# Kernel optimization log

Hardware: AMD Instinct MI355X
Metric: run time of the kernel (lower is better)

Reference implementation:

```python
import math
import jax, jax.numpy as jnp
from jax import lax
import numpy as np

D_MODEL = 1024
BATCH = 8
SEQ = 4096
DEPTH = 4
DEC_BATCH = 2
DEC_SEQ = 16384

N_META = 16
GRID_W = 64
EPS = 1e-6
NEG = -1e30
S5_WIDTH = 256
S5_GROUP = 16
S5_GROUPS = S5_WIDTH // S5_GROUP
S5_STATE = 64
NA_HEADS = 8
NA_HEAD_DIM = 64
NA_WIDTH = NA_HEADS * NA_HEAD_DIM
NA_ROWS = 8
NA_COLS = 16
NA_QBLOCK = 16
NA_KBLOCK = NA_QBLOCK + NA_COLS
HG_HEADS = 4
HG_DK = 64
HG_DV = 64
HG_WIDTH = HG_HEADS * HG_DK
HG_CHUNK = 64
FFN_HIDDEN = -(-8 * D_MODEL // (3 * 256)) * 256
IN_SIZES = [S5_WIDTH, NA_WIDTH, NA_WIDTH, NA_WIDTH, HG_WIDTH, HG_WIDTH, HG_WIDTH, HG_WIDTH, HG_WIDTH, D_MODEL, D_MODEL, D_MODEL]
IN_WIDTH = sum(IN_SIZES)


def rms_norm(x, g):
    xf = x.astype(jnp.float32)
    y = xf * lax.rsqrt(jnp.mean(xf * xf, axis=-1, keepdims=True) + EPS)
    return (y * g.astype(jnp.float32)).astype(x.dtype)


def s5_scan_dir(u, a_re, a_im, log_dt, b_re, b_im, c_re, c_im, reverse):
    dt = jnp.exp(log_dt)[:, None]
    mag = jnp.exp(a_re * dt)
    lbar_re = mag * jnp.cos(a_im * dt)
    lbar_im = mag * jnp.sin(a_im * dt)
    den = a_re * a_re + a_im * a_im
    nr = lbar_re - 1.0
    ni = lbar_im
    z_re = (nr * a_re + ni * a_im) / den
    z_im = (ni * a_re - nr * a_im) / den
    bbar_re = z_re[..., None] * b_re - z_im[..., None] * b_im
    bbar_im = z_re[..., None] * b_im + z_im[..., None] * b_re
    bu_re = jnp.einsum('blgc,gpc->blgp', u, bbar_re)
    bu_im = jnp.einsum('blgc,gpc->blgp', u, bbar_im)
    lr = jnp.broadcast_to(lbar_re, bu_re.shape)
    li = jnp.broadcast_to(lbar_im, bu_re.shape)

    def combine(e1, e2):
        a1r, a1i, b1r, b1i = e1
        a2r, a2i, b2r, b2i = e2
        return (a1r * a2r - a1i * a2i, a1r * a2i + a1i * a2r,
                a2r * b1r - a2i * b1i + b2r, a2r * b1i + a2i * b1r + b2i)

    _, _, xr, xi = lax.associative_scan(combine, (lr, li, bu_re, bu_im), axis=1, reverse=reverse)
    return jnp.einsum('blgp,gcp->blgc', xr, c_re) - jnp.einsum('blgp,gcp->blgc', xi, c_im)


def s5_mixer(u, a_re, a_im, log_dt, b_re, b_im, c_re, c_im, d_skip, w_glu):
    f32 = jnp.float32
    bsz, L, _ = u.shape
    uf = u.astype(f32)
    ug = uf.reshape(bsz, L, S5_GROUPS, S5_GROUP)
    y = (s5_scan_dir(ug, a_re[0].astype(f32), a_im[0].astype(f32), log_dt[0].astype(f32), b_re[0].astype(f32),
                     b_im[0].astype(f32), c_re[0].astype(f32), c_im[0].astype(f32), False)
         + s5_scan_dir(ug, a_re[1].astype(f32), a_im[1].astype(f32), log_dt[1].astype(f32), b_re[1].astype(f32),
                       b_im[1].astype(f32), c_re[1].astype(f32), c_im[1].astype(f32), True))
    y = y.reshape(bsz, L, S5_WIDTH) + d_skip.astype(f32) * uf
    y = jax.nn.gelu(y)
    y = y * jax.nn.sigmoid(y @ w_glu.astype(f32))
    return y.astype(u.dtype)


def neighborhood_attention(q, k, v, rpb):
    bsz, L, _ = q.shape
    n_tok = L - N_META
    rows = n_tok // GRID_W
    kr = min(NA_ROWS, rows)
    scale = NA_HEAD_DIM ** -0.5
    q = q.reshape(bsz, L, NA_HEADS, NA_HEAD_DIM) * scale
    k = k.reshape(bsz, L, NA_HEADS, NA_HEAD_DIM)
    v = v.reshape(bsz, L, NA_HEADS, NA_HEAD_DIM)
    qm, km, vm = q[:, :N_META], k[:, :N_META], v[:, :N_META]
    sm = jnp.einsum('bqhd,bkhd->bhqk', qm, km).astype(jnp.float32)
    om = jnp.einsum('bhqk,bkhd->bqhd', jax.nn.softmax(sm, axis=-1).astype(v.dtype), vm)
    grid = lambda t: t[:, N_META:].reshape(bsz, rows, GRID_W, NA_HEADS, NA_HEAD_DIM)
    qg, kg, vg = grid(q), grid(k), grid(v)
    ncb = GRID_W // NA_QBLOCK
    qcols = np.arange(GRID_W).reshape(ncb, NA_QBLOCK)
    ks = np.clip(np.arange(ncb) * NA_QBLOCK - NA_COLS // 2, 0, GRID_W - NA_KBLOCK)
    kcols = ks[:, None] + np.arange(NA_KBLOCK)
    wstart = np.clip(qcols - NA_COLS // 2, 0, GRID_W - NA_COLS)
    colmask = (kcols[:, None, :] >= wstart[..., None]) & (kcols[:, None, :] < wstart[..., None] + NA_COLS)
    dcol = np.clip(kcols[:, None, :] - qcols[..., None], -(NA_COLS - 1), NA_COLS - 1) + NA_COLS - 1
    mask = np.broadcast_to(colmask[:, :, None, :], (ncb, NA_QBLOCK, kr, NA_KBLOCK)).reshape(ncb, NA_QBLOCK, kr * NA_KBLOCK)
    rpb = rpb.astype(jnp.float32)

    def row_fn(args):
        r, q_row = args
        rs = jnp.clip(r - NA_ROWS // 2, 0, rows - kr)
        k_strip = lax.dynamic_slice_in_dim(kg, rs, kr, axis=1)
        v_strip = lax.dynamic_slice_in_dim(vg, rs, kr, axis=1)
        k_blk = k_strip[:, :, kcols].transpose(0, 2, 1, 3, 4, 5).reshape(bsz, ncb, kr * NA_KBLOCK, NA_HEADS, NA_HEAD_DIM)
        v_blk = v_strip[:, :, kcols].transpose(0, 2, 1, 3, 4, 5).reshape(bsz, ncb, kr * NA_KBLOCK, NA_HEADS, NA_HEAD_DIM)
        q_blk = q_row.reshape(bsz, ncb, NA_QBLOCK, NA_HEADS, NA_HEAD_DIM)
        drow = rs + jnp.arange(kr) - r + NA_ROWS - 1
        bias = rpb[:, drow][:, :, dcol]
        bias = bias.transpose(0, 2, 3, 1, 4).reshape(NA_HEADS, ncb, NA_QBLOCK, kr * NA_KBLOCK)
        s_loc = jnp.einsum('bnqhd,bnkhd->bhnqk', q_blk, k_blk).astype(jnp.float32) + bias
        s_loc = jnp.where(mask, s_loc, NEG)
        s_meta = jnp.einsum('bnqhd,bmhd->bhnqm', q_blk, km).astype(jnp.float32)
        p = jax.nn.softmax(jnp.concatenate([s_meta, s_loc], axis=-1), axis=-1).astype(v.dtype)
        o = (jnp.einsum('bhnqm,bmhd->bnqhd', p[..., :N_META], vm)
             + jnp.einsum('bhnqk,bnkhd->bnqhd', p[..., N_META:], v_blk))
        return o.reshape(bsz, GRID_W, NA_HEADS, NA_HEAD_DIM)

    og = lax.map(row_fn, (jnp.arange(rows), qg.transpose(1, 0, 2, 3, 4)))
    og = og.transpose(1, 0, 2, 3, 4).reshape(bsz, n_tok, NA_WIDTH)
    return jnp.concatenate([om.reshape(bsz, N_META, NA_WIDTH), og], axis=1)


def chunk_recurrence(q, k, v, g):
    bsz, Lp, nh, dk = q.shape
    dv = v.shape[-1]
    nc = Lp // HG_CHUNK
    to_chunks = lambda t: t.reshape(bsz, nc, HG_CHUNK, nh, t.shape[-1]).transpose(1, 0, 3, 2, 4)
    tri = np.tril(np.ones((HG_CHUNK, HG_CHUNK), dtype=bool))[:, :, None]

    def step(S, xs):
        qc, kc, vc, gc = xs
        b = jnp.cumsum(gc, axis=2)
        o_inter = jnp.einsum('bhcd,bhde->bhce', qc * jnp.exp(b), S)
        diff = b[:, :, :, None, :] - b[:, :, None, :, :]
        decay = jnp.where(tri, jnp.exp(jnp.where(tri, diff, 0.0)), 0.0)
        att = jnp.einsum('bhid,bhjd,bhijd->bhij', qc, kc, decay)
        o_intra = jnp.einsum('bhij,bhje->bhie', att, vc)
        b_last = b[:, :, -1:, :]
        S = jnp.exp(b_last[:, :, 0, :, None]) * S + jnp.einsum('bhjd,bhje->bhde', kc * jnp.exp(b_last - b), vc)
        return S, o_inter + o_intra

    S0 = jnp.zeros((bsz, nh, dk, dv), jnp.float32)
    _, o = lax.scan(step, S0, (to_chunks(q), to_chunks(k), to_chunks(v), to_chunks(g)))
    return o.transpose(1, 0, 3, 2, 4).reshape(bsz, Lp, nh, dv)


def hgrn2_mixer(q, f_fwd, f_bwd, i, g_out, lb, onorm_g):
    f32 = jnp.float32
    bsz, L, _ = q.shape
    pad = HG_CHUNK - N_META
    heads = lambda t: jnp.pad(t.astype(f32), ((0, 0), (pad, 0), (0, 0))).reshape(bsz, L + pad, HG_HEADS, -1)
    qh = heads(jax.nn.silu(q.astype(f32)))
    vh = heads(i)
    lb = lb.astype(f32)

    def gates(f):
        ff = f.astype(f32)
        fg = lb + (1.0 - lb) * jax.nn.sigmoid(ff)
        log_f = jnp.log(fg)
        kk = (1.0 - lb) * jax.nn.sigmoid(-ff)
        return heads(kk), heads(log_f)

    kf, gf = gates(f_fwd)
    kb, gb = gates(f_bwd)
    flip = lambda t: jnp.flip(t, axis=1)
    o = chunk_recurrence(qh, kf, vh, gf) + flip(chunk_recurrence(flip(qh), flip(kb), flip(vh), flip(gb)))
    o = o[:, pad:]
    o = o * lax.rsqrt(jnp.mean(o * o, axis=-1, keepdims=True) + EPS) * onorm_g.astype(f32)
    o = o.reshape(bsz, L, HG_WIDTH) * jax.nn.silu(g_out.astype(f32))
    return o.astype(q.dtype)


def hybrid_layer(h, lb, norm1_g, w_in, s5_a_re, s5_a_im, s5_log_dt, s5_b_re, s5_b_im, s5_c_re, s5_c_im,
                 s5_d, s5_w_glu, na_rpb, hg_onorm_g, w_up_a, w_up_b, w_up_c, w_o, norm2_g,
                 w_ffn_gate, w_ffn_up, w_ffn_down):
    xn = rms_norm(h, norm1_g)
    z = xn @ w_in
    (u_a, q_b, k_b, v_b, q_c, f_cf, f_cb, i_c, g_c, gt_a, gt_b, gt_c) = jnp.split(
        z, list(np.cumsum(IN_SIZES)[:-1]), axis=-1)
    y_a = s5_mixer(u_a, s5_a_re, s5_a_im, s5_log_dt, s5_b_re, s5_b_im, s5_c_re, s5_c_im, s5_d, s5_w_glu) @ w_up_a
    y_b = neighborhood_attention(q_b, k_b, v_b, na_rpb) @ w_up_b
    y_c = hgrn2_mixer(q_c, f_cf, f_cb, i_c, g_c, lb, hg_onorm_g) @ w_up_c
    mix = jax.nn.sigmoid(gt_a) * y_a + jax.nn.sigmoid(gt_b) * y_b + jax.nn.sigmoid(gt_c) * y_c
    h = h + mix @ w_o
    hn = rms_norm(h, norm2_g)
    h = h + (jax.nn.silu(hn @ w_ffn_gate) * (hn @ w_ffn_up)) @ w_ffn_down
    return h


def trunk(x, lbs, meta_tokens, norm1_g, w_in, s5_a_re, s5_a_im, s5_log_dt, s5_b_re, s5_b_im, s5_c_re, s5_c_im,
          s5_d, s5_w_glu, na_rpb, hg_onorm_g, w_up_a, w_up_b, w_up_c, w_o, norm2_g,
          w_ffn_gate, w_ffn_up, w_ffn_down, final_norm_g):
    bsz = x.shape[0]
    meta = jnp.broadcast_to(meta_tokens[None].astype(x.dtype), (bsz, N_META, D_MODEL))
    h = jnp.concatenate([meta, x], axis=1)
    for l in range(DEPTH):
        h = hybrid_layer(h, lbs[l], norm1_g[l], w_in[l], s5_a_re[l], s5_a_im[l], s5_log_dt[l], s5_b_re[l],
                         s5_b_im[l], s5_c_re[l], s5_c_im[l], s5_d[l], s5_w_glu[l], na_rpb[l], hg_onorm_g[l],
                         w_up_a[l], w_up_b[l], w_up_c[l], w_o[l], norm2_g[l],
                         w_ffn_gate[l], w_ffn_up[l], w_ffn_down[l])
    h = rms_norm(h, final_norm_g)
# ... rest of the reference not shown
```

## Files before the change

kernel.hip:

```cpp
#include <hip/hip_runtime.h>
#include <hip/hip_cooperative_groups.h>
#include <cstdio>
#include <cstdint>
namespace cg = cooperative_groups;

#define LAS __attribute__((address_space(3)))
typedef unsigned short bf16_t;
typedef short bf16x8 __attribute__((ext_vector_type(8)));
typedef float f32x4 __attribute__((ext_vector_type(4)));
typedef unsigned u32x4 __attribute__((ext_vector_type(4)));
typedef unsigned u32x2 __attribute__((ext_vector_type(2)));

#define WAVE_SYNC() asm volatile("s_waitcnt lgkmcnt(0)" ::: "memory")
__device__ __forceinline__ int opaque_tid() { int t = threadIdx.x; asm volatile("" : "+v"(t)); return t; }

__device__ __forceinline__ unsigned f2bf(float f) { unsigned u = __builtin_bit_cast(unsigned, f); return (u + 0x7fffu + ((u >> 16) & 1u)) >> 16; }
__device__ __forceinline__ unsigned pk2(float lo, float hi) { return f2bf(lo) | (f2bf(hi) << 16); }
__device__ __forceinline__ float bf2f(bf16_t b) { return __builtin_bit_cast(float, (unsigned)b << 16); }
__device__ __forceinline__ float bflo(unsigned w) { return __builtin_bit_cast(float, w << 16); }
__device__ __forceinline__ float bfhi(unsigned w) { return __builtin_bit_cast(float, w & 0xffff0000u); }
__device__ __forceinline__ float sigm(float x) { return 1.f / (1.f + __expf(-x)); }
__device__ __forceinline__ float gelu_tanh(float y) { const float a = 0.7978845608028654f * (y + 0.044715f * y * y * y); const float th = 1.f - 2.f / (__expf(2.f * a) + 1.f); return 0.5f * y * (1.f + th); }
__device__ __forceinline__ u32x4 pack8(f32x4 a, f32x4 b) { u32x4 w; w.x = pk2(a[0], a[1]); w.y = pk2(a[2], a[3]); w.z = pk2(b[0], b[1]); w.w = pk2(b[2], b[3]); return w; }
__device__ __forceinline__ float wave_sum(float v) {
// ... 87 lines not shown
        if (!has_next) break;
#pragma unroll
        for (int a = 0; a < 2; ++a)
#pragma unroll
            for (int b = 0; b < 2; ++b)
#pragma unroll
                for (int m = 0; m < 4; ++m)
#pragma unroll
                    for (int n = 0; n < 2; ++n) acc[a][b][m][n] = (f32x4){0.f, 0.f, 0.f, 0.f};
        cur = nxt; cA = nA; cB = nB; ++ui;
        if (wr == 1) PG8_BAR;
    }
    PG8_WAIT_V(0);
    PG8_BAR;
#undef PG8_SA
#undef PG8_SB
#undef PG8_STAGE
#undef PG8_LDA
#undef PG8_LDB
#undef PG8_MMA
#undef PG8_WAIT_V
#undef PG8_WAIT_L
#undef PG8_BAR
#undef PG8_SCHED
}

__device__ __forceinline__ float row_rstd(const float* ssq, int row) {
    const f32x4 s0 = *(const f32x4*)(ssq + (size_t)row * 4);
    const float ss = (s0[0] + s0[1]) + (s0[2] + s0[3]);
    return rsqrtf(ss * (1.0f / 1024.0f) + 1e-6f);
}
struct EpiZ {
    bf16_t* z; const float* ssq; bf16_t* vt; int vt_ld;
    __device__ __forceinline__ void operator()(const f32x4 (&acc)[2][2][4][2], const Unit& u, int wr, int wc, int fr, int fq) const {
        const int row0 = u.pm * BM + wr * 64 + fr, col0 = u.pn * BM + wc * 32 + 8 * fq;
#pragma unroll
        for (int ai = 0; ai < 2; ++ai)
#pragma unroll
            for (int m = 0; m < 4; ++m) {
                const int row = row0 + ai * HALF + m * 16; const float rs = row_rstd(ssq, row);
#pragma unroll
                for (int bj = 0; bj < 2; ++bj) {
                    const u32x4 w = pack8(acc[ai][bj][m][0] * rs, acc[ai][bj][m][1] * rs);
                    *(u32x4*)(z + (size_t)row * ZSTR + col0 + bj * HALF) = w;
                }
            }
    }
};
struct EpiGlu {
    bf16_t* z;
    __device__ __forceinline__ void operator()(const f32x4 (&acc)[2][2][4][2], const Unit& u, int wr, int wc, int fr, int fq) const {
        const int row0 = u.pm * BM + wr * 64 + fr, col0 = wc * 32 + 8 * fq;
#pragma unroll
        for (int ai = 0; ai < 2; ++ai)
#pragma unroll
            for (int m = 0; m < 4; ++m) {
                const int row = row0 + ai * HALF + m * 16;
#pragma unroll
                for (int bj = 0; bj < 2; ++bj) {
                    bf16_t* zp = z + (size_t)row * ZSTR + col0 + bj * HALF;
                    const u32x4 y = *(const u32x4*)(zp + 512);
                    const f32x4 a0 = acc[ai][bj][m][0], a1 = acc[ai][bj][m][1];
                    f32x4 o0, o1;
                    o0[0] = bflo(y.x) * sigm(a0[0]); o0[1] = bfhi(y.x) * sigm(a0[1]); o0[2] = bflo(y.y) * sigm(a0[2]); o0[3] = bfhi(y.y) * sigm(a0[3]);
                    o1[0] = bflo(y.z) * sigm(a1[0]); o1[1] = bfhi(y.z) * sigm(a1[1]); o1[2] = bflo(y.w) * sigm(a1[2]); o1[3] = bfhi(y.w) * sigm(a1[3]);
                    *(u32x4*)zp = pack8(o0, o1);
                }
            }
    }
};
template <int MODE> struct EpiMix {
    bf16_t* z; int goff;
    __device__ __forceinline__ void operator()(const f32x4 (&acc)[2][2][4][2], const Unit& u, int wr, int wc, int fr, int fq) const {
        const int row0 = u.pm * BM + wr * 64 + fr, col0 = u.pn * BM + wc * 32 + 8 * fq;
#pragma unroll
        for (int ai = 0; ai < 2; ++ai)
#pragma unroll
            for (int mp = 0; mp < 2; ++mp) {
                u32x4 gv[2][2], pv[2][2];
#pragma unroll
                for (int mm = 0; mm < 2; ++mm)
#pragma unroll
                    for (int bj = 0; bj < 2; ++bj) { const bf16_t* zr = z + (size_t)(row0 + ai * HALF + (mp * 2 + mm) * 16) * ZSTR + col0 + bj * HALF;
                        gv[mm][bj] = *(const u32x4*)(zr + goff); if (MODE == 1) pv[mm][bj] = *(const u32x4*)(zr + 1024); }
#pragma unroll
                for (int mm = 0; mm < 2; ++mm) {
                    const int m = mp * 2 + mm; const int row = row0 + ai * HALF + m * 16;
#pragma unroll
                    for (int bj = 0; bj < 2; ++bj) {
                        bf16_t* zr = z + (size_t)row * ZSTR + col0 + bj * HALF;
                        const u32x4 gq = gv[mm][bj];
                        const f32x4 a0 = acc[ai][bj][m][0], a1 = acc[ai][bj][m][1];
                        f32x4 o0, o1;
                        o0[0] = sigm(bflo(gq.x)) * a0[0]; o0[1] = sigm(bfhi(gq.x)) * a0[1]; o0[2] = sigm(bflo(gq.y)) * a0[2]; o0[3] = sigm(bfhi(gq.y)) * a0[3];
                        o1[0] = sigm(bflo(gq.z)) * a1[0]; o1[1] = sigm(bfhi(gq.z)) * a1[1]; o1[2] = sigm(bflo(gq.w)) * a1[2]; o1[3] = sigm(bfhi(gq.w)) * a1[3];
                        if (MODE == 1) { const u32x4 p = pv[mm][bj];
                            o0[0] += bflo(p.x); o0[1] += bfhi(p.x); o0[2] += bflo(p.y); o0[3] += bfhi(p.y); o1[0] += bflo(p.z); o1[1] += bfhi(p.z); o1[2] += bflo(p.w); o1[3] += bfhi(p.w); }
                        *(u32x4*)(zr + 1024) = pack8(o0, o1);
                    }
                }
            }
    }
};
struct EpiRes {
    float* h; bf16_t* hb; float* ssq; LAS float* red;
    __device__ __forceinline__ void operator()(const f32x4 (&acc)[2][2][4][2], const Unit& u, int wr, int wc, int fr, int fq) const {
        const int row0 = u.pm * BM + wr * 64 + fr, col0 = u.pn * BM + wc * 32 + 8 * fq;
#pragma unroll
        for (int ai = 0; ai < 2; ++ai)
#pragma unroll
            for (int mp = 0; mp < 2; ++mp) {
                f32x4 hv[2][2][2];
#pragma unroll
                for (int mm = 0; mm < 2; ++mm)
#pragma unroll
                    for (int bj = 0; bj < 2; ++bj) { const float* hp = h + (size_t)(row0 + ai * HALF + (mp * 2 + mm) * 16) * 1024 + col0 + bj * HALF; hv[mm][bj][0] = *(const f32x4*)hp; hv[mm][bj][1] = *(const f32x4*)(hp + 4); }
#pragma unroll
                for (int mm = 0; mm < 2; ++mm) {
                    const int m = mp * 2 + mm; const int row = row0 + ai * HALF + m * 16; float part = 0.f;
#pragma unroll
                    for (int bj = 0; bj < 2; ++bj) {
// ... 28 lines not shown
#pragma unroll
                    for (int i = 0; i < 4; ++i) { const float gg = acc[ai][0][m][n][i] * rs, uu = acc[ai][1][m][n][i] * rs; o[n][i] = gg * sigm(gg) * uu; }
                *(u32x4*)(act + (size_t)row * 2816 + col0) = pack8(o[0], o[1]);
            }
    }
};
struct UberEpi { int mode, i0; unsigned char *p0, *p1, *p2; };
__device__ __forceinline__ void run_epi(const UberEpi& E, LAS unsigned char* lds, const f32x4 (&acc)[2][2][4][2], const Unit& u, int wr, int wc, int fr, int fq) {
    switch (E.mode) {
        case 0: { EpiZ e{(bf16_t*)E.p0, (const float*)E.p1, (bf16_t*)E.p2, E.i0}; e(acc, u, wr, wc, fr, fq); break; }
        case 1: { EpiGlu e{(bf16_t*)E.p0}; e(acc, u, wr, wc, fr, fq); break; }
        case 2: { EpiMix<0> e{(bf16_t*)E.p0, E.i0}; e(acc, u, wr, wc, fr, fq); break; }
        case 3: { EpiMix<1> e{(bf16_t*)E.p0, E.i0}; e(acc, u, wr, wc, fr, fq); break; }
        case 4: { EpiRes e{(float*)E.p0, (bf16_t*)E.p1, (float*)E.p2, (LAS float*)(lds + 131072)}; e(acc, u, wr, wc, fr, fq); break; }
        default: { EpiAct e{(bf16_t*)E.p0, (const float*)E.p1}; e(acc, u, wr, wc, fr, fq); break; }
    }
}
}

constexpr int NLAYER = 4, DM = 1024, ZN = 6144, ZW = 6208  , FFH = 2816, RG = 16384, RMAIN = 65536, VTLD = RG + 64  ;
constexpr size_t al256(size_t x) { return (x + 255) & ~(size_t)255; }
constexpr size_t WS_HB = 0;
constexpr size_t WS_SSQ = WS_HB + (size_t)RMAIN * DM * 2;
constexpr size_t WS_Z = WS_SSQ + (size_t)RMAIN * 4 * 4;
constexpr size_t WS_YB = WS_Z + (size_t)RG * ZW * 2;
constexpr size_t WS_VT = WS_YB + (size_t)RG * 512 * 2;
constexpr size_t WS_HGU = WS_VT + (size_t)512 * VTLD * 2;
constexpr size_t WS_HGP = WS_HGU + (size_t)260 * 8 * 4096 * 4;
constexpr size_t WS_S5S = WS_HGP + (size_t)260 * 8 * 64 * 4;
constexpr size_t WS_W = WS_S5S + (size_t)260 * 2048 * 8;
constexpr size_t W_IN = 0, W_UPA = W_IN + (size_t)6144 * 1024 * 2, W_UPB = W_UPA + (size_t)1024 * 256 * 2, W_UPC = W_UPB + (size_t)1024 * 512 * 2,
                 W_O = W_UPC + (size_t)1024 * 256 * 2, W_GU = W_O + (size_t)1024 * 1024 * 2, W_DN = W_GU + (size_t)5632 * 1024 * 2, W_GLU = W_DN + (size_t)1024 * 2816 * 2,
                 W_END = W_GLU + (size_t)256 * 256 * 2;
constexpr size_t WS_TAB = WS_W + W_END;
constexpr size_t T_LBAR = 0, T_L16 = T_LBAR + 2048 * 8, T_L64 = T_L16 + 2048 * 8, T_BFRAG = T_L64 + 2048 * 8, T_CFRAG = T_BFRAG + (size_t)32 * 8 * 64 * 16,
                 T_LB = T_CFRAG + (size_t)32 * 4 * 64 * 16, T_END = T_LB + 256 * 4;
constexpr size_t WS_META = al256(WS_TAB + T_END);
constexpr size_t M_H = 0, M_HB = M_H + (size_t)256 * 1024 * 4, M_SSQ = M_HB + (size_t)256 * 1024 * 2, M_Z = M_SSQ + (size_t)256 * 4 * 4, M_YB = M_Z + (size_t)256 * ZW * 2,
                 M_VT = M_YB + (size_t)256 * 512 * 2, M_ACT = M_VT + (size_t)512 * 256 * 2, M_END = M_ACT + (size_t)256 * FFH * 2;
constexpr size_t WS_CTL = al256(WS_META + M_END);
constexpr size_t CTL_BYTES = 16384;
constexpr size_t WS_TOTAL = WS_CTL + CTL_BYTES;
constexpr int LDS_ST_OFF = 135168;
constexpr int LDS_BYTES = 147456;

struct Args {
    const float *x_prompt, *x_sample, *meta_tokens, *norm1_g, *w_in, *a_re, *a_im, *log_dt, *b_re, *b_im, *c_re, *c_im, *s5_d, *w_glu, *rpb, *lb_logits, *onorm_g,
        *w_up_a, *w_up_b, *w_up_c, *w_o, *norm2_g, *w_gate, *w_up, *w_down, *final_g;
    float* out; unsigned char* ws;
};

__device__ __forceinline__ unsigned long long ufl(unsigned long long v) { const unsigned lo = __builtin_amdgcn_readfirstlane((unsigned)v), hi = __builtin_amdgcn_readfirstlane((unsigned)(v >> 32)); return ((unsigned long long)hi << 32) | lo; }
#define GAS __attribute__((address_space(1)))
#define KA(f) ((decltype(Args::f))(GAS char*)ufl((unsigned long long)(((const volatile Args*)__builtin_amdgcn_kernarg_segment_ptr())->f)))
#define KAF(f) ((const float*)KA(f))
struct Ctx {
    bf16_t *hb, *z, *yb, *vt; float *ssq, *hgu, *hgp, *s5s;
    bf16_t *w; const float *lbar, *l16, *l64; const bf16_t *bfrag, *cfrag; const float* lb;
    float* mh; bf16_t *mhb, *mz, *myb, *mvt, *mact; float* mssq;
};

__device__ __forceinline__ void tr_item(const float* W, int K, int N, bf16_t* WT, const float* kscale, int mode, LAS float* scr, int item, int lane, bool valid) {
    const int nblk = N / 32, kb = item / nblk, nb = item % nblk, k0 = 64 * kb, n0 = 32 * nb;
    if (valid) {
#pragma unroll 8
    for (int i = 0; i < 32; ++i) { const int kk = 2 * i + (lane >> 5); float v = W[(size_t)(k0 + kk) * N + n0 + (lane & 31)]; if (kscale) v *= kscale[k0 + kk]; scr[kk * 33 + (lane & 31)] = v; }
    }
    __syncthreads();
    const int c = lane & 7;
    int drow0 = n0; if (mode) drow0 = (n0 >> 7) * 256 + (n0 & 127) + (mode == 2 ? 128 : 0);
    if (valid) {
#pragma unroll
    for (int j = 0; j < 4; ++j) { const int n = (lane >> 3) + 8 * j; const LAS float* s = scr + (8 * c) * 33 + n;
        u32x4 o; o.x = pk2(s[0 * 33], s[1 * 33]); o.y = pk2(s[2 * 33], s[3 * 33]); o.z = pk2(s[4 * 33], s[5 * 33]); o.w = pk2(s[6 * 33], s[7 * 33]);
        *(u32x4*)(WT + (size_t)(drow0 + n) * K + k0 + 8 * c) = o; }
    }
    __syncthreads();
}

__device__ __forceinline__ void prep_layer(const Ctx& X, int l, LAS unsigned char* lds, int G) {
    const int tid_ = opaque_tid(); const int wave = __builtin_amdgcn_readfirstlane(tid_ >> 6), lane = tid_ & 63;
    LAS float* scr = (LAS float*)(lds + wave * 16384);
    const int gw = blockIdx.x * 8 + wave, NGW = G * 8;
    constexpr int I0 = 16 * 192, I1 = 4 * 32, I2 = 8 * 32, I3 = 4 * 32, I4 = 16 * 32, I5 = 16 * 88, I6 = 16 * 88, I7 = 44 * 32, I8 = 4 * 8;
    constexpr int NIT = I0 + I1 + I2 + I3 + I4 + I5 + I6 + I7 + I8;
    unsigned char* wb = (unsigned char*)X.w;
    for (int it0 = 0; it0 < NIT; it0 += NGW) {
        const int it = it0 + gw; const bool valid = it < NIT;
        int r = valid ? it : 0;
        if (r < I0) { tr_item(KAF(w_in) + (size_t)l * 1024 * 6144, 1024, 6144, (bf16_t*)(wb + W_IN), KAF(norm1_g) + l * 1024, 0, scr, r, lane, valid); continue; } r -= I0;
        if (r < I1) { tr_item(KAF(w_up_a) + (size_t)l * 256 * 1024, 256, 1024, (bf16_t*)(wb + W_UPA), nullptr, 0, scr, r, lane, valid); continue; } r -= I1;
        if (r < I2) { tr_item(KAF(w_up_b) + (size_t)l * 512 * 1024, 512, 1024, (bf16_t*)(wb + W_UPB), nullptr, 0, scr, r, lane, valid); continue; } r -= I2;
        if (r < I3) { tr_item(KAF(w_up_c) + (size_t)l * 256 * 1024, 256, 1024, (bf16_t*)(wb + W_UPC), nullptr, 0, scr, r, lane, valid); continue; } r -= I3;
        if (r < I4) { tr_item(KAF(w_o) + (size_t)l * 1024 * 1024, 1024, 1024, (bf16_t*)(wb + W_O), nullptr, 0, scr, r, lane, valid); continue; } r -= I4;
        if (r < I5) { tr_item(KAF(w_gate) + (size_t)l * 1024 * 2816, 1024, 2816, (bf16_t*)(wb + W_GU), KAF(norm2_g) + l * 1024, 1, scr, r, lane, valid); continue; } r -= I5;
        if (r < I6) { tr_item(KAF(w_up) + (size_t)l * 1024 * 2816, 1024, 2816, (bf16_t*)(wb + W_GU), KAF(norm2_g) + l * 1024, 2, scr, r, lane, valid); continue; } r -= I6;
        if (r < I7) { tr_item(KAF(w_down) + (size_t)l * 2816 * 1024, 2816, 1024, (bf16_t*)(wb + W_DN), nullptr, 0, scr, r, lane, valid); continue; } r -= I7;
        tr_item(KAF(w_glu) + (size_t)l * 256 * 256, 256, 256, (bf16_t*)(wb + W_GLU), nullptr, 0, scr, r, lane, valid);
    }
    const int gt = blockIdx.x * 512 + tid_;
    if (gt < 2048) {
        const int dg = gt >> 6, p = gt & 63;
        const size_t pb = ((size_t)l * 32 + dg);
        const float are = KAF(a_re)[pb * 64 + p], aim = KAF(a_im)[pb * 64 + p], dt = expf(KAF(log_dt)[pb]);
        const float mag = expf(are * dt); float sn, cs; sincosf(aim * dt, &sn, &cs);
        const float lr = mag * cs, li = mag * sn;
        const float den = are * are + aim * aim, nr = lr - 1.0f, ni = li;
// ... 99 lines not shown
                                    const bf16x8 av = __builtin_bit_cast(bf16x8, aw);
                                    yacc[stt][mt] = __builtin_amdgcn_mfma_f32_16x16x32_bf16(av, cfr[ks], yacc[stt][mt], 0, 0, 0);
                                }
                            }
                        }
                    }
                    __syncthreads();
                }
            }
            if (!OUT) { st[0] = xr; st[1] = xi; }
        }
        if (OUT) {
            const float dsk = s5d[g * 16 + fr];
            float uv[16];
#pragma unroll
            for (int q4 = 0; q4 < 4; ++q4)
#pragma unroll
                for (int r = 0; r < 4; ++r) { uv[q4 * 4 + r] = 0.f; if (q4 * 16 < T) uv[q4 * 4 + r] = bf2f(zc[(size_t)(q4 * 16 + fq * 4 + r) * ZW + g * 16 + fr]); }
#pragma unroll
            for (int stt = 0; stt < 2; ++stt)
#pragma unroll
                for (int mt = 0; mt < 2; ++mt) {
                    if (stt * 32 + mt * 16 < T) {
#pragma unroll
                        for (int r = 0; r < 4; ++r) {
                            const int t = stt * 32 + mt * 16 + fq * 4 + r;
                            const float y = gelu_tanh(yacc[stt][mt][r] + dsk * uv[(stt * 2 + mt) * 4 + r]);
                            zc[(size_t)t * ZW + 512 + g * 16 + fr] = (bf16_t)f2bf(y);
                        }
                    }
                }
        }
    }
}

__device__ __forceinline__ void s5_passB(const Ctx& X, const Grp& gp, int gtid, int GT) {
    const int n = gp.nseq * 2048;
    for (int e = gtid; e < n; e += GT) {
        const int sl = e >> 11, r = e & 2047, dir = r >> 10;
        const float l16r = X.l16[r * 2], l16i = X.l16[r * 2 + 1], l64r = X.l64[r * 2], l64i = X.l64[r * 2 + 1];
        float sr = 0.f, si = 0.f;
        for (int k0 = 0; k0 < gp.nch; k0 += 8) {
            float er[8], ei[8];
#pragma unroll
            for (int j = 0; j < 8; ++j) { const int k = k0 + j; if (k < gp.nch) { const int c = dir ? gp.nch - 1 - k : k; const float* pp = X.s5s + ((size_t)(sl * gp.nch + c) * 2048 + r) * 2; er[j] = pp[0]; ei[j] = pp[1]; } else { er[j] = 0.f; ei[j] = 0.f; } }
#pragma unroll
            for (int j = 0; j < 8; ++j) { const int k = k0 + j; if (k < gp.nch) { const int c = dir ? gp.nch - 1 - k : k; float* pp = X.s5s + ((size_t)(sl * gp.nch + c) * 2048 + r) * 2; pp[0] = sr; pp[1] = si;
                    const float pr = c == 0 ? l16r : l64r, pi = c == 0 ? l16i : l64i;
                    const float nr = pr * sr - pi * si + er[j], ni = pr * si + pi * sr + ei[j]; sr = nr; si = ni; } }
        }
    }
}

template <bool OUT>
__device__ __forceinline__ void hg_chunk(const Ctx& X, LAS float* gt, LAS bf16_t* ot, const bf16_t* zc, int T, int ci, int wave, int lane) {
    const int h = wave >> 1, dir = wave & 1;
    float S[64];
    float* U = X.hgu + ((size_t)ci * 8 + wave) * 4096;
    if (OUT) {
#pragma unroll
        for (int d = 0; d < 64; ++d) S[d] = U[d * 64 + lane];
    } else {
#pragma unroll
        for (int d = 0; d < 64; ++d) S[d] = 0.f;
    }
    const float lbv = X.lb[h * 64 + lane], oml = 1.f - lbv; float P = 1.f;
    const int fcol = (dir ? 2304 : 2048) + h * 64 + lane, qcol = 1792 + h * 64 + lane, vcol = 2560 + h * 64 + lane;
    const int ns8 = T >> 3;
    bf16_t rq[8], rf[8], rv[8];
    {
        const int sb0 = dir ? (ns8 - 1) : 0;
#pragma unroll
        for (int j = 0; j < 8; ++j) { const bf16_t* zr = zc + (size_t)(sb0 * 8 + j) * ZW; rq[j] = zr[qcol]; rf[j] = zr[fcol]; rv[j] = zr[vcol]; }
    }
#pragma unroll 1
    for (int s8 = 0; s8 < ns8; ++s8) {
        const int sb = dir ? (ns8 - 1 - s8) : s8;
#pragma unroll
        for (int j = 0; j < 8; ++j) {
            const float q = bf2f(rq[j]), ff = bf2f(rf[j]);
            const float sg = sigm(ff), fg = lbv + oml * sg, kk = oml * (1.f - sg);
            gt[j * 256 + lane] = fg; gt[j * 256 + 64 + lane] = kk; gt[j * 256 + 128 + lane] = q * sigm(q); gt[j * 256 + 192 + lane] = bf2f(rv[j]);
            P *= fg;
        }
        __syncthreads();
        if (s8 + 1 < ns8) {
            const int sbn = dir ? (ns8 - 2 - s8) : s8 + 1;
#pragma unroll
            for (int j = 0; j < 8; ++j) { const bf16_t* zr = zc + (size_t)(sbn * 8 + j) * ZW; rq[j] = zr[qcol]; rf[j] = zr[fcol]; rv[j] = zr[vcol]; }
        }
#pragma unroll 1
        for (int jj = 0; jj < 8; ++jj) {
            const int j = dir ? 7 - jj : jj;
            const LAS float* gj = gt + j * 256;
            const float v = gj[192 + lane];
            float o = 0.f;
#pragma unroll
            for (int d4 = 0; d4 < 16; ++d4) {
                const f32x4 f4 = *(const LAS f32x4*)(gj + d4 * 4), k4 = *(const LAS f32x4*)(gj + 64 + d4 * 4);
#pragma unroll
                for (int i = 0; i < 4; ++i) S[d4 * 4 + i] = f4[i] * S[d4 * 4 + i] + k4[i] * v;
                if (OUT) { const f32x4 q4 = *(const LAS f32x4*)(gj + 128 + d4 * 4);
#pragma unroll
                    for (int i = 0; i < 4; ++i) o += S[d4 * 4 + i] * q4[i]; }
                if ((d4 & 3) == 3) __builtin_amdgcn_sched_barrier(0);
            }
            if (OUT) ot[(sb * 8 + j) * 64 + lane] = (bf16_t)f2bf(o);
        }
        __syncthreads();
    }
    if (!OUT) {
#pragma unroll
        for (int d = 0; d < 64; ++d) U[d * 64 + lane] = S[d];
        X.hgp[((size_t)ci * 8 + wave) * 64 + lane] = P;
    }
}

__device__ __forceinline__ void hg_passB(const Ctx& X, const Grp& gp, int gtid, int GT) {
    const int n = gp.nseq * 32768;
    for (int e = gtid; e < n; e += GT) {
        const int sl = e >> 15, r = e & 32767, hd = r >> 12, de = r & 4095, d = de >> 6, dir = hd & 1;
        float s = 0.f;
        for (int k0 = 0; k0 < gp.nch; k0 += 8) {
            float u[8], pv[8];
#pragma unroll
            for (int j = 0; j < 8; ++j) { const int k = k0 + j; if (k < gp.nch) { const int c = dir ? gp.nch - 1 - k : k; const size_t cb = (size_t)(sl * gp.nch + c) * 8 + hd; u[j] = X.hgu[cb * 4096 + de]; pv[j] = X.hgp[cb * 64 + d]; } else { u[j] = 0.f; pv[j] = 0.f; } }
#pragma unroll
            for (int j = 0; j < 8; ++j) { const int k = k0 + j; if (k < gp.nch) { const int c = dir ? gp.nch - 1 - k : k; const size_t cb = (size_t)(sl * gp.nch + c) * 8 + hd; X.hgu[cb * 4096 + de] = s; s = pv[j] * s + u[j]; } }
        }
    }
}

typedef short v4i16_t __attribute__((ext_vector_type(4)));
__device__ __forceinline__ v4i16_t vtr16(const LAS unsigned char* p) { return __builtin_amdgcn_ds_read_tr16_b64_v4i16((LAS v4i16_t*)p); }
__device__ __forceinline__ void na_task(const Ctx& X, const float* rpb, const Grp& gp, int sl, int task, bool metaq, int wave, int lane, LAS unsigned char* vl) {
    const int h = wave, fr = lane & 15, fq = lane >> 4;
    const int s = gp.s0 + sl, rows = gp.Lr >> 6;
    int r = 0, n = 0, rs = 0, ks = 0;
    const bf16_t* qptr; bf16_t* optr; size_t ostride = 512;
    if (metaq) { qptr = X.mz + (size_t)(s * 16 + fr) * ZW; optr = X.myb + (size_t)(s * 16) * 512; }
    else {
        r = task >> 2; n = task & 3;
        rs = r - 4; rs = rs < 0 ? 0 : (rs > rows - 8 ? rows - 8 : rs);
        ks = 16 * n - 8; ks = ks < 0 ? 0 : (ks > 32 ? 32 : ks);
        const size_t qrow0 = (size_t)sl * gp.Lr + r * 64 + 16 * n;
        qptr = X.z + (qrow0 + fr) * ZW; optr = X.yb + qrow0 * 512;
    }
    bf16x8 qf[2];
#pragma unroll
    for (int kk = 0; kk < 2; ++kk) qf[kk] = *(const bf16x8*)(qptr + 256 + h * 64 + 32 * kk + 8 * fq);
    f32x4 sc[17];
    {
        const bf16_t* kp = X.mz + (size_t)(s * 16 + fr) * ZW + 768 + h * 64 + 8 * fq;
        f32x4 c = (f32x4){0.f, 0.f, 0.f, 0.f};
#pragma unroll
        for (int kk = 0; kk < 2; ++kk) c = __builtin_amdgcn_mfma_f32_16x16x32_bf16(*(const bf16x8*)(kp + 32 * kk), qf[kk], c, 0, 0, 0);
        sc[0] = c * 0.125f;
    }
    const int qc = 16 * n + fr;
    int wstart = qc - 8; wstart = wstart < 0 ? 0 : (wstart > 48 ? 48 : wstart);
    const size_t krow_base = (size_t)sl * gp.Lr + (size_t)rs * 64 + ks;
    if (!metaq) {
#pragma unroll
        for (int tb = 0; tb < 2; ++tb) {
            bf16x8 kf[8][2]; float bz[8][4];
#pragma unroll
            for (int t4 = 0; t4 < 8; ++t4) {
                const int tt = tb * 8 + t4, kj = tt >> 1, half = tt & 1;
                const bf16_t* kp = X.z + (krow_base + kj * 64 + 16 * half + fr) * ZW + 768 + h * 64 + 8 * fq;
                kf[t4][0] = *(const bf16x8*)kp; kf[t4][1] = *(const bf16x8*)(kp + 32);
            }
#pragma unroll
            for (int t4 = 0; t4 < 8; ++t4) {
                const int tt = tb * 8 + t4, kj = tt >> 1, half = tt & 1;
                const float* rp = rpb + (h * 15 + (rs + kj - r + 7)) * 31;
#pragma unroll
                for (int i = 0; i < 4; ++i) { int dc = ks + 16 * half + 4 * fq + i - qc; dc = dc < -15 ? -15 : (dc > 15 ? 15 : dc); bz[t4][i] = rp[dc + 15]; }
            }
            __builtin_amdgcn_sched_barrier(0);
#pragma unroll
            for (int t4 = 0; t4 < 8; ++t4) {
                const int tt = tb * 8 + t4, half = tt & 1;
                f32x4 c = (f32x4){0.f, 0.f, 0.f, 0.f};
                c = __builtin_amdgcn_mfma_f32_16x16x32_bf16(kf[t4][0], qf[0], c, 0, 0, 0);
                c = __builtin_amdgcn_mfma_f32_16x16x32_bf16(kf[t4][1], qf[1], c, 0, 0, 0);
#pragma unroll
                for (int i = 0; i < 4; ++i) {
// ... 164 lines not shown
    }
    else if (ph == 6) { gm.A = z + 1024; gm.lda = ZW; gm.Bt = (const bf16_t*)(wb + W_O); gm.N = DM; gm.K = DM; ep.mode = 4; ep.p0 = (unsigned char*)h; ep.p1 = (unsigned char*)hb; ep.p2 = (unsigned char*)ssq; }
    else if (ph == 7) { gm.A = hb; gm.lda = DM; gm.Bt = (const bf16_t*)(wb + W_GU); gm.N = 2 * FFH; gm.K = DM; ep.mode = 5; ep.p0 = (unsigned char*)act; ep.p1 = (unsigned char*)ssq; }
    else { gm.A = act; gm.lda = FFH; gm.Bt = (const bf16_t*)(wb + W_DN); gm.N = DM; gm.K = FFH; ep.mode = 4; ep.p0 = (unsigned char*)h; ep.p1 = (unsigned char*)hb; ep.p2 = (unsigned char*)ssq; }
    return true;
}

__device__ __forceinline__ void prologue(int G) {
    const int tid_ = opaque_tid(); const int lane = tid_ & 63, gw = blockIdx.x * 8 + __builtin_amdgcn_readfirstlane(tid_ >> 6), NGW = G * 8;
    const Ctx X = make_ctx(((unsigned char*)KA(ws)));
    for (int row = gw; row < RMAIN + 256; row += NGW) {
        const bool ismeta = row >= RMAIN; const int mr = row - RMAIN;
        const float* src = ismeta ? (mr < 160 ? KAF(meta_tokens) + (size_t)(mr & 15) * DM : nullptr) : (row < 32768 ? KAF(x_prompt) + (size_t)row * DM : KAF(x_sample) + (size_t)(row - 32768) * DM);
        float* hd = ismeta ? X.mh + (size_t)mr * DM : ((float*)KA(out)) + (size_t)row * DM;
        bf16_t* hbd = ismeta ? X.mhb + (size_t)mr * DM : X.hb + (size_t)row * DM;
        float* sq = ismeta ? X.mssq + (size_t)mr * 4 : X.ssq + (size_t)row * 4;
        float ss = 0.f;
#pragma unroll
        for (int j = 0; j < 4; ++j) {
            f32x4 v = (f32x4){0.f, 0.f, 0.f, 0.f}; if (src) v = *(const f32x4*)(src + j * 256 + lane * 4);
            *(f32x4*)(hd + j * 256 + lane * 4) = v;
            *(u32x2*)(hbd + j * 256 + lane * 4) = (u32x2){pk2(v[0], v[1]), pk2(v[2], v[3])};
            ss += (v[0] * v[0] + v[1] * v[1]) + (v[2] * v[2] + v[3] * v[3]);
        }
        ss = wave_sum(ss);
        if (lane < 4) sq[lane] = lane == 0 ? ss : 0.f;
    }
}

__device__ __forceinline__ void mixer_phase_A(int l, int g, LAS unsigned char* lds, int G, int bid) {
    const int tid_ = opaque_tid(); const int lane = tid_ & 63, wave = __builtin_amdgcn_readfirstlane(tid_ >> 6);
    const Ctx X = make_ctx(((unsigned char*)KA(ws))); const Grp gp = make_grp(g);
    const float* rpb = KAF(rpb) + (size_t)l * 8 * 15 * 31; const float* s5d = KAF(s5_d) + l * 256;
    const int nna = gp.nseq * (gp.Lr / 16), nmq = gp.nseq, nct = gp.nseq * (gp.nch - 1);
    const int ntask = nna + nmq + 2 * nct;
    const bool xmap = (nna % 256 == 0) && ((volatile LAS unsigned*)(lds + LDS_ST_OFF))[4] != 0u;
    if (xmap) {
        const int xcc = (int)((volatile LAS unsigned*)(lds + LDS_ST_OFF))[2], xrk = (int)((volatile LAS unsigned*)(lds + LDS_ST_OFF))[3];
        const int per = gp.Lr / 16, nx = nna / 8, rounds = nna / 256;
        for (int i = 0; i < rounds; ++i) { const int t = xcc * nx + xrk + 32 * i; na_task(X, rpb, gp, t / per, t % per, false, wave, lane, lds + wave * 9216); }
    }
    for (int t = bid + (xmap ? nna : 0); t < ntask; t += G) {
        __syncthreads();
        if (t < nna) { const int per = gp.Lr / 16; na_task(X, rpb, gp, t / per, t % per, false, wave, lane, lds + wave * 9216); }
        else if (t < nna + nmq) { na_task(X, rpb, gp, t - nna, 0, true, wave, lane, lds + wave * 9216); }
        else {
            const int u = t - nna - nmq; const bool isS5 = u < nct; const int v = isS5 ? u : u - nct;
            const int sl = v / (gp.nch - 1), c1 = v % (gp.nch - 1) + 1;
            for (int c = (c1 == 1 ? 0 : c1); c <= c1; ++c) {
                __syncthreads();
                const int ci = sl * gp.nch + c; const int T = c == 0 ? 16 : 64;
                bf16_t* zc = c == 0 ? X.mz + (size_t)((gp.s0 + sl) * 16) * ZW : X.z + ((size_t)sl * gp.Lr + 64 * (c - 1)) * ZW;
                if (isS5) s5_chunk<false>(X, s5d, (LAS float*)(lds + wave * 16896), zc, T, ci, wave, lane);
                else hg_chunk<false>(X, (LAS float*)(lds + wave * 8192), (LAS bf16_t*)(lds + 65536 + wave * 8192), zc, T, ci, wave, lane);
            }
        }
    }
}

__device__ __forceinline__ void mixer_phase_C(int l, int g, LAS unsigned char* lds, int G, int bid) {
    const int tid_ = opaque_tid(); const int lane = tid_ & 63, wave = __builtin_amdgcn_readfirstlane(tid_ >> 6);
    const Ctx X = make_ctx(((unsigned char*)KA(ws))); const Grp gp = make_grp(g);
    const float* s5d = KAF(s5_d) + l * 256; const float* ong = KAF(onorm_g) + l * 64;
    const int nct = gp.nseq * (gp.nch - 1);
    for (int t = bid; t < 2 * nct; t += G) {
        const bool isS5 = t < nct; const int v = isS5 ? t : t - nct;
        const int sl = v / (gp.nch - 1), c1 = v % (gp.nch - 1) + 1;
        for (int c = (c1 == 1 ? 0 : c1); c <= c1; ++c) {
            __syncthreads();
            const int ci = sl * gp.nch + c; const int T = c == 0 ? 16 : 64;
            bf16_t* zc = c == 0 ? X.mz + (size_t)((gp.s0 + sl) * 16) * ZW : X.z + ((size_t)sl * gp.Lr + 64 * (c - 1)) * ZW;
            if (isS5) s5_chunk<true>(X, s5d, (LAS float*)(lds + wave * 16896), zc, T, ci, wave, lane);
            else {
                hg_chunk<true>(X, (LAS float*)(lds + wave * 8192), (LAS bf16_t*)(lds + 65536 + wave * 8192), zc, T, ci, wave, lane);
                __syncthreads();
                const int h = wave >> 1, half = wave & 1;
                const LAS bf16_t* of = (const LAS bf16_t*)(lds + 65536 + (2 * h) * 8192); const LAS bf16_t* ob = (const LAS bf16_t*)(lds + 65536 + (2 * h + 1) * 8192);
                const float gn = ong[lane];
                const int tt0 = half * (T / 2);
                float gov[32];
#pragma unroll
                for (int i = 0; i < 32; ++i) { gov[i] = 0.f; if (i < T / 2) gov[i] = bf2f(zc[(size_t)(tt0 + i) * ZW + 2816 + h * 64 + lane]); }
#pragma unroll
                for (int i = 0; i < 32; ++i) {
                    if (i < T / 2) {
                        const int tt = tt0 + i;
                        const float o = bf2f(of[tt * 64 + lane]) + bf2f(ob[tt * 64 + lane]);
                        const float ms = wave_sum(o * o) * (1.0f / 64.0f);
                        const float go = gov[i];
                        zc[(size_t)tt * ZW + 256 + h * 64 + lane] = (bf16_t)f2bf(o * rsqrtf(ms + 1e-6f) * gn * (go * sigm(go)));
                    }
                }
            }
        }
    }
}

__global__ void __launch_bounds__(512, 2) fwd_kernel(Args a) {
    extern __shared__ __attribute__((aligned(16))) unsigned char lds_raw[];
    LAS unsigned char* lds = (LAS unsigned char*)lds_raw;
    const int G = gridDim.x, bid = blockIdx.x;

    if (threadIdx.x < 2) ((volatile LAS unsigned*)(lds + LDS_ST_OFF))[threadIdx.x] = 0u;
    if (threadIdx.x == 0) { const unsigned xc = xb_xcc_id(); const unsigned rk = xb_add((unsigned*)(KA(ws) + WS_CTL) + XB_XCNT(xc), 1u);
        ((volatile LAS unsigned*)(lds + LDS_ST_OFF))[2] = xc; ((volatile LAS unsigned*)(lds + LDS_ST_OFF))[3] = rk; }
    __syncthreads();
    prologue(G);
// ... 66 lines not shown
```

Baseline: 18.60 ms.

## Use MFMA for HGRN2 chunk state pass, prefetch in passB and GLU epilogue

```diff
diff --git a/kernel.hip b/kernel.hip
--- a/kernel.hip
+++ b/kernel.hip
@@ -163,14 +163,19 @@
     __device__ __forceinline__ void operator()(const f32x4 (&acc)[2][2][4][2], const Unit& u, int wr, int wc, int fr, int fq) const {
         const int row0 = u.pm * BM + wr * 64 + fr, col0 = wc * 32 + 8 * fq;
 #pragma unroll
-        for (int ai = 0; ai < 2; ++ai)
+        for (int ai = 0; ai < 2; ++ai) {
+            u32x4 yv[4][2];
+#pragma unroll
+            for (int m = 0; m < 4; ++m)
+#pragma unroll
+                for (int bj = 0; bj < 2; ++bj) yv[m][bj] = *(const u32x4*)(z + (size_t)(row0 + ai * HALF + m * 16) * ZSTR + col0 + bj * HALF + 512);
 #pragma unroll
             for (int m = 0; m < 4; ++m) {
                 const int row = row0 + ai * HALF + m * 16;
 #pragma unroll
                 for (int bj = 0; bj < 2; ++bj) {
                     bf16_t* zp = z + (size_t)row * ZSTR + col0 + bj * HALF;
-                    const u32x4 y = *(const u32x4*)(zp + 512);
+                    const u32x4 y = yv[m][bj];
                     const f32x4 a0 = acc[ai][bj][m][0], a1 = acc[ai][bj][m][1];
                     f32x4 o0, o1;
                     o0[0] = bflo(y.x) * sigm(a0[0]); o0[1] = bfhi(y.x) * sigm(a0[1]); o0[2] = bflo(y.y) * sigm(a0[2]); o0[3] = bfhi(y.y) * sigm(a0[3]);
@@ -178,6 +183,7 @@
                     *(u32x4*)zp = pack8(o0, o1);
                 }
             }
+        }
     }
 };
 template <int MODE> struct EpiMix {
@@ -312,7 +318,12 @@
 
 __device__ __forceinline__ unsigned long long ufl(unsigned long long v) { const unsigned lo = __builtin_amdgcn_readfirstlane((unsigned)v), hi = __builtin_amdgcn_readfirstlane((unsigned)(v >> 32)); return ((unsigned long long)hi << 32) | lo; }
 #define GAS __attribute__((address_space(1)))
-#define KA(f) ((decltype(Args::f))(GAS char*)ufl((unsigned long long)(((const volatile Args*)__builtin_amdgcn_kernarg_segment_ptr())->f)))
+template <int OFF> __device__ __forceinline__ unsigned long long ka_load() {
+    unsigned long long v; const unsigned long long kp = ufl((unsigned long long)__builtin_amdgcn_kernarg_segment_ptr());
+    asm volatile("s_load_dwordx2 %0, %1, %2\n\ts_waitcnt lgkmcnt(0)" : "=s"(v) : "s"(kp), "n"(OFF));
+    return v;
+}
+#define KA(f) ((decltype(Args::f))(GAS char*)ka_load<(int)__builtin_offsetof(Args, f)>())
 #define KAF(f) ((const float*)KA(f))
 struct Ctx {
     bf16_t *hb, *z, *yb, *vt; float *ssq, *hgu, *hgp, *s5s;
@@ -518,6 +529,8 @@
     }
 }
 
+typedef short v4i16_t __attribute__((ext_vector_type(4)));
+__device__ __forceinline__ v4i16_t vtr16(const LAS unsigned char* p) { return __builtin_amdgcn_ds_read_tr16_b64_v4i16((LAS v4i16_t*)p); }
 template <bool OUT>
 __device__ __forceinline__ void hg_chunk(const Ctx& X, LAS float* gt, LAS bf16_t* ot, const bf16_t* zc, int T, int ci, int wave, int lane) {
     const int h = wave >> 1, dir = wave & 1;
@@ -582,23 +595,90 @@
     }
 }
 
+__device__ __forceinline__ void hg_passA_mfma(const Ctx& X, LAS unsigned char* wl, const bf16_t* zc, int T, int ci, int wave, int lane) {
+    const int h = wave >> 1, dir = wave & 1, fq = lane >> 4, l16 = lane & 15, r8 = lane >> 3, pc = lane & 7;
+    LAS unsigned char* kl = wl; LAS unsigned char* vl = wl + 4608;
+    const float lbv = X.lb[h * 64 + lane], oml = 1.f - lbv;
+    const int fcol = (dir ? 2304 : 2048) + h * 64 + lane, vcolb = 2560 + h * 64 + pc * 8;
+    f32x4 acc[4][4];
+#pragma unroll
+    for (int a = 0; a < 4; ++a)
+#pragma unroll
+        for (int b = 0; b < 4; ++b) acc[a][b] = (f32x4){0.f, 0.f, 0.f, 0.f};
+    float run = 1.f;
+    const int nh = (T + 31) >> 5;
+#pragma unroll 1
+    for (int hh = 0; hh < nh; ++hh) {
+        const int hb = dir ? hh : (nh - 1 - hh); const int t0 = hb * 32; const int tn = (T - t0) < 32 ? (T - t0) : 32;
+        u32x4 vr[4];
+#pragma unroll
+        for (int i = 0; i < 4; ++i) { const int rr = i * 8 + r8; vr[i] = (u32x4){0u, 0u, 0u, 0u}; if (rr < tn) vr[i] = *(const u32x4*)(zc + (size_t)(t0 + rr) * ZW + vcolb); }
+        __syncthreads();
+#pragma unroll 1
+        for (int bt = 0; bt < 2; ++bt) {
+            const int j0 = (dir ? bt : 1 - bt) * 16;
+            bf16_t rf[16];
+#pragma unroll
+            for (int j = 0; j < 16; ++j) { rf[j] = 0; if (j0 + j < tn) rf[j] = zc[(size_t)(t0 + j0 + j) * ZW + fcol]; }
+#pragma unroll
+            for (int jj = 0; jj < 16; ++jj) {
+                const int jl = dir ? jj : 15 - jj; const int j = j0 + jl;
+                float kh = 0.f;
+                if (j < tn) { const float sg = sigm(bf2f(dir ? rf[jj] : rf[15 - jj])); kh = oml * (1.f - sg) * run; run *= lbv + oml * sg; }
+                *(LAS bf16_t*)(kl + j * 144 + lane * 2) = (bf16_t)f2bf(kh);
+            }
+        }
+#pragma unroll
+        for (int i = 0; i < 4; ++i) *(LAS u32x4*)(vl + (i * 8 + r8) * 144 + pc * 16) = vr[i];
+        __syncthreads();
+        const int roff = (4 * fq + (l16 >> 2)) * 144 + (4 * (l16 & 3)) * 2;
+        bf16x8 af[4];
+#pragma unroll
+        for (int mt = 0; mt < 4; ++mt) { const v4i16_t ta = vtr16(kl + roff + mt * 32), tb = vtr16(kl + roff + 16 * 144 + mt * 32); af[mt] = (bf16x8){ta[0], ta[1], ta[2], ta[3], tb[0], tb[1], tb[2], tb[3]}; }
+#pragma unroll
+        for (int nt = 0; nt < 4; ++nt) {
+            const v4i16_t ta = vtr16(vl + roff + nt * 32), tb = vtr16(vl + roff + 16 * 144 + nt * 32);
+            const bf16x8 bfv = (bf16x8){ta[0], ta[1], ta[2], ta[3], tb[0], tb[1], tb[2], tb[3]};
+#pragma unroll
+            for (int mt = 0; mt < 4; ++mt) acc[mt][nt] = __builtin_amdgcn_mfma_f32_16x16x32_bf16(af[mt], bfv, acc[mt][nt], 0, 0, 0);
+        }
+    }
+    float* U = X.hgu + ((size_t)ci * 8 + wave) * 4096 + (4 * fq) * 64 + l16;
+#pragma unroll
+    for (int mt = 0; mt < 4; ++mt) {
+#pragma unroll
+        for (int r = 0; r < 4; ++r)
+#pragma unroll
+            for (int nt = 0; nt < 4; ++nt) U[(16 * mt + r) * 64 + 16 * nt] = acc[mt][nt][r];
+        __builtin_amdgcn_sched_barrier(0);
+    }
+    X.hgp[((size_t)ci * 8 + wave) * 64 + lane] = run;
+}
+
 __device__ __forceinline__ void hg_passB(const Ctx& X, const Grp& gp, int gtid, int GT) {
     const int n = gp.nseq * 32768;
     for (int e = gtid; e < n; e += GT) {
         const int sl = e >> 15, r = e & 32767, hd = r >> 12, de = r & 4095, d = de >> 6, dir = hd & 1;
+        const size_t cb0 = (size_t)(sl * gp.nch) * 8 + hd; const int cstep = dir ? -8 : 8; const size_t cfirst = dir ? cb0 + (size_t)(gp.nch - 1) * 8 : cb0;
         float s = 0.f;
-        for (int k0 = 0; k0 < gp.nch; k0 += 8) {
-            float u[8], pv[8];
-#pragma unroll
-            for (int j = 0; j < 8; ++j) { const int k = k0 + j; if (k < gp.nch) { const int c = dir ? gp.nch - 1 - k : k; const size_t cb = (size_t)(sl * gp.nch + c) * 8 + hd; u[j] = X.hgu[cb * 4096 + de]; pv[j] = X.hgp[cb * 64 + d]; } else { u[j] = 0.f; pv[j] = 0.f; } }
-#pragma unroll
-            for (int j = 0; j < 8; ++j) { const int k = k0 + j; if (k < gp.nch) { const int c = dir ? gp.nch - 1 - k : k; const size_t cb = (size_t)(sl * gp.nch + c) * 8 + hd; X.hgu[cb * 4096 + de] = s; s = pv[j] * s + u[j]; } }
-        }
-    }
-}
-
-typedef short v4i16_t __attribute__((ext_vector_type(4)));
-__device__ __forceinline__ v4i16_t vtr16(const LAS unsigned char* p) { return __builtin_amdgcn_ds_read_tr16_b64_v4i16((LAS v4i16_t*)p); }
+        float u[2][8], pv[2][8];
+#pragma unroll
+        for (int j = 0; j < 8; ++j) { u[0][j] = 0.f; pv[0][j] = 0.f; if (j < gp.nch) { const size_t cb = cfirst + (long)j * cstep; u[0][j] = X.hgu[cb * 4096 + de]; pv[0][j] = X.hgp[cb * 64 + d]; } }
+        for (int k0 = 0; k0 < gp.nch; k0 += 16) {
+#pragma unroll
+            for (int hb = 0; hb < 2; ++hb) {
+                const int kb = k0 + hb * 8;
+                if (kb < gp.nch) {
+#pragma unroll
+                    for (int j = 0; j < 8; ++j) { const int k = kb + 8 + j; u[1 - hb][j] = 0.f; pv[1 - hb][j] = 0.f; if (k < gp.nch) { const size_t cb = cfirst + (long)k * cstep; u[1 - hb][j] = X.hgu[cb * 4096 + de]; pv[1 - hb][j] = X.hgp[cb * 64 + d]; } }
+#pragma unroll
+                    for (int j = 0; j < 8; ++j) { const int k = kb + j; if (k < gp.nch) { const size_t cb = cfirst + (long)k * cstep; X.hgu[cb * 4096 + de] = s; s = pv[hb][j] * s + u[hb][j]; } }
+                }
+            }
+        }
+    }
+}
+
 __device__ __forceinline__ void na_task(const Ctx& X, const float* rpb, const Grp& gp, int sl, int task, bool metaq, int wave, int lane, LAS unsigned char* vl) {
     const int h = wave, fr = lane & 15, fq = lane >> 4;
     const int s = gp.s0 + sl, rows = gp.Lr >> 6;
@@ -869,7 +949,7 @@
                 const int ci = sl * gp.nch + c; const int T = c == 0 ? 16 : 64;
                 bf16_t* zc = c == 0 ? X.mz + (size_t)((gp.s0 + sl) * 16) * ZW : X.z + ((size_t)sl * gp.Lr + 64 * (c - 1)) * ZW;
                 if (isS5) s5_chunk<false>(X, s5d, (LAS float*)(lds + wave * 16896), zc, T, ci, wave, lane);
-                else hg_chunk<false>(X, (LAS float*)(lds + wave * 8192), (LAS bf16_t*)(lds + 65536 + wave * 8192), zc, T, ci, wave, lane);
+                else hg_passA_mfma(X, lds + wave * 9216, zc, T, ci, wave, lane);
             }
         }
     }
```

Result: faster. 18.09 ms (-2.8%).
